# Kernel optimization log

Measured on AMD Instinct MI355X. Metric: run time of the kernel, lower is better.

## Reference

```python
import math
import jax, jax.numpy as jnp
from jax import lax
import numpy as np

D_MODEL = 2048
BATCH = 4
SEQ = 2048
DEPTH = 2

GRID_W = 64
CTX_LEN = 256
N_MOD = 6
SSM_WIDTH = D_MODEL // 2
SSM_GROUP = 16
SSM_GROUPS = SSM_WIDTH // SSM_GROUP
SSM_STATE = 64
DT_MIN = 0.001
DT_MAX = 0.1
NA_HEADS = 16
NA_HEAD_DIM = 64
NA_WIDTH = NA_HEADS * NA_HEAD_DIM
WIN_R = 8
WIN_C = 16
ROPE_BASE = 10000.0
D_FF = 4 * D_MODEL
NORM_EPS = 1e-6
PROJ_WIDTH = SSM_WIDTH + 3 * NA_WIDTH + 2 * D_MODEL


def rms_norm(x, g):
    xf = x.astype(jnp.float32)
    y = xf * lax.rsqrt(jnp.mean(xf * xf, axis=-1, keepdims=True) + NORM_EPS)
    return (y * g.astype(jnp.float32)).astype(x.dtype)


def modulate(x, shift, scale):
    return x * (1.0 + scale) + shift


def axial_rope(x, rows, cols):
    nf = NA_HEAD_DIM // 4
    half = NA_HEAD_DIM // 2
    inv = ROPE_BASE ** (-jnp.arange(nf, dtype=jnp.float32) / nf)

    def rot(xp, pos):
        ang = pos.astype(jnp.float32)[:, None] * inv
        cos = jnp.cos(ang)[None, :, None, :]
        sin = jnp.sin(ang)[None, :, None, :]
        x1, x2 = xp[..., :nf], xp[..., nf:]
        return jnp.concatenate([x1 * cos - x2 * sin, x1 * sin + x2 * cos], axis=-1)

    xf = x.astype(jnp.float32)
    out = jnp.concatenate([rot(xf[..., :half], rows), rot(xf[..., half:], cols)], axis=-1)
    return out.astype(x.dtype)


def s5_discretise(lam_re, lam_im, log_dt, b_re, b_im):
    lam = lax.complex(lam_re.astype(jnp.float32), lam_im.astype(jnp.float32))
    dt = jnp.exp(log_dt.astype(jnp.float32))[:, None]
    lam_bar = jnp.exp(lam * dt)
    b = lax.complex(b_re.astype(jnp.float32), b_im.astype(jnp.float32))
    b_bar = ((lam_bar - 1.0) / lam)[..., None] * b
    return lam_bar, b_bar


def _lin_comb(e_i, e_j):
    a_i, b_i = e_i
    a_j, b_j = e_j
    return a_j * a_i, a_j * b_i + b_j


def s5_scan(u, lam_bar, b_bar, s0, reverse):
    bu = jnp.einsum('gpc,btgc->btgp', b_bar, u.astype(jnp.complex64))
    if s0 is not None:
        first = -1 if reverse else 0
        bu = bu.at[:, first].add(lam_bar * s0)
    a = jnp.broadcast_to(lam_bar, bu.shape)
    _, states = lax.associative_scan(_lin_comb, (a, bu), axis=1, reverse=reverse)
    return states


def s5_readout(states, c_re, c_im):
    cmat = lax.complex(c_re.astype(jnp.float32), c_im.astype(jnp.float32))
    return jnp.real(jnp.einsum('gcp,btgp->btgc', cmat, states))


def s5_mixer(u_lat, u_ctx, lam_re, lam_im, log_dt, b_re, b_im, c_re, c_im, d_skip, with_ctx_out):
    bsz, t_len, _ = u_lat.shape
    c_len = u_ctx.shape[1]
    ul = u_lat.astype(jnp.float32).reshape(bsz, t_len, SSM_GROUPS, SSM_GROUP)
    uc = u_ctx.astype(jnp.float32).reshape(bsz, c_len, SSM_GROUPS, SSM_GROUP)
    dg = d_skip.astype(jnp.float32).reshape(SSM_GROUPS, SSM_GROUP)
    y_lat = ul * dg
    y_ctx = uc * dg
    for dirn, reverse in ((0, False), (1, True)):
        lam_bar, b_bar = s5_discretise(lam_re[dirn], lam_im[dirn], log_dt[dirn], b_re[dirn], b_im[dirn])
        st_ctx = s5_scan(uc, lam_bar, b_bar, None, reverse)
        s0 = st_ctx[:, 0] if reverse else st_ctx[:, -1]
        st_lat = s5_scan(ul, lam_bar, b_bar, s0, reverse)
        y_lat = y_lat + s5_readout(st_lat, c_re[dirn], c_im[dirn])
        if with_ctx_out:
            y_ctx = y_ctx + s5_readout(st_ctx, c_re[dirn], c_im[dirn])
    y_lat = y_lat.reshape(bsz, t_len, SSM_WIDTH).astype(u_lat.dtype)
    y_ctx = y_ctx.reshape(bsz, c_len, SSM_WIDTH).astype(u_ctx.dtype)
    return y_lat, y_ctx


def s5_glu(y, w_val, w_glu):
    a = jax.nn.gelu(y)
    return (a @ w_val) * jax.nn.sigmoid(a @ w_glu)


def neighbourhood_attention(q, k, v, k_ctx, v_ctx, rpb):
    bsz, t_len, n_h, dh = q.shape
    rows = t_len // GRID_W
    kr = min(WIN_R, rows)
    kc = min(WIN_C, GRID_W)
    nk = kr * kc
    qg = q.reshape(bsz, rows, GRID_W, n_h, dh)
    kg = k.reshape(bsz, rows, GRID_W, n_h, dh)
    vg = v.reshape(bsz, rows, GRID_W, n_h, dh)
    cols = np.arange(GRID_W)
    c0 = np.clip(cols - kc // 2, 0, GRID_W - kc)
    col_idx = c0[:, None] + np.arange(kc)[None, :]
    col_off = col_idx - cols[:, None] + (WIN_C - 1)
    bias_c = rpb.astype(jnp.float32)[:, :, col_off]
    scale = dh ** -0.5

    def one_row(r):
        r0 = jnp.clip(r - kr // 2, 0, rows - kr)
        q_r = lax.dynamic_index_in_dim(qg, r, axis=1, keepdims=False)
        k_rows = lax.dynamic_slice_in_dim(kg, r0, kr, axis=1)
        v_rows = lax.dynamic_slice_in_dim(vg, r0, kr, axis=1)
        k_win = k_rows[:, :, col_idx].transpose(0, 2, 1, 3, 4, 5).reshape(bsz, GRID_W, nk, n_h, dh)
        v_win = v_rows[:, :, col_idx].transpose(0, 2, 1, 3, 4, 5).reshape(bsz, GRID_W, nk, n_h, dh)
        row_off = r0 + jnp.arange(kr) - r + (WIN_R - 1)
        bias = jnp.take(bias_c, row_off, axis=1)
        bias = bias.transpose(0, 2, 1, 3).reshape(n_h, GRID_W, nk)
        s_loc = jnp.einsum('bwhd,bwkhd->bhwk', q_r, k_win).astype(jnp.float32) * scale + bias
        s_ctx = jnp.einsum('bwhd,blhd->bhwl', q_r, k_ctx).astype(jnp.float32) * scale
        p = jax.nn.softmax(jnp.concatenate([s_loc, s_ctx], axis=-1), axis=-1).astype(v.dtype)
        return (jnp.einsum('bhwk,bwkhd->bwhd', p[..., :nk], v_win)
                + jnp.einsum('bhwl,blhd->bwhd', p[..., nk:], v_ctx))

    out = lax.map(one_row, jnp.arange(rows))
    return out.transpose(1, 0, 2, 3, 4).reshape(bsz, t_len, n_h * dh)


def context_attention(q, k, v):
    s = jnp.einsum('blhd,bmhd->bhlm', q, k).astype(jnp.float32) * (NA_HEAD_DIM ** -0.5)
    p = jax.nn.softmax(s, axis=-1).astype(v.dtype)
    o = jnp.einsum('bhlm,bmhd->blhd', p, v)
    return o.reshape(q.shape[0], q.shape[1], NA_WIDTH)


def mixer_sublayer(h, hc, w_in, lam_re, lam_im, log_dt, b_re, b_im, c_re, c_im, d_skip,
                   w_ssm_val, w_ssm_glu, rpb, w_na_proj, w_out, with_ctx_out):
    bsz, t_len, _ = h.shape
    c_len = hc.shape[1]
    s1 = SSM_WIDTH
    s2 = s1 + NA_WIDTH
    s3 = s2 + NA_WIDTH
    s4 = s3 + NA_WIDTH
    s5 = s4 + D_MODEL
    proj = h @ w_in
    projc = hc @ w_in
    u, q, k, v, g_s, g_n = (proj[..., :s1], proj[..., s1:s2], proj[..., s2:s3],
                            proj[..., s3:s4], proj[..., s4:s5], proj[..., s5:])
    uc, qc, kc_, vc, g_sc, g_nc = (projc[..., :s1], projc[..., s1:s2], projc[..., s2:s3],
                                   projc[..., s3:s4], projc[..., s4:s5], projc[..., s5:])
    y_s, y_sc = s5_mixer(u, uc, lam_re, lam_im, log_dt, b_re, b_im, c_re, c_im, d_skip, with_ctx_out)
    br_s = s5_glu(y_s, w_ssm_val, w_ssm_glu)
    pos = jnp.arange(t_len)
    rows_pos, cols_pos = pos // GRID_W, pos % GRID_W
    qh = axial_rope(q.reshape(bsz, t_len, NA_HEADS, NA_HEAD_DIM), rows_pos, cols_pos)
    kh = axial_rope(k.reshape(bsz, t_len, NA_HEADS, NA_HEAD_DIM), rows_pos, cols_pos)
    vh = v.reshape(bsz, t_len, NA_HEADS, NA_HEAD_DIM)
    kch = kc_.reshape(bsz, c_len, NA_HEADS, NA_HEAD_DIM)
    vch = vc.reshape(bsz, c_len, NA_HEADS, NA_HEAD_DIM)
    br_n = neighbourhood_attention(qh, kh, vh, kch, vch, rpb) @ w_na_proj
    out = (jax.nn.sigmoid(g_s) * br_s + jax.nn.sigmoid(g_n) * br_n) @ w_out
    if not with_ctx_out:
        return out, None
    br_sc = s5_glu(y_sc, w_ssm_val, w_ssm_glu)
    qch = qc.reshape(bsz, c_len, NA_HEADS, NA_HEAD_DIM)
    br_nc = context_attention(qch, kch, vch) @ w_na_proj
    outc = (jax.nn.sigmoid(g_sc) * br_sc + jax.nn.sigmoid(g_nc) * br_nc) @ w_out
    return out, outc


def sq_relu_mlp(h, w_fc1, w_fc2):
    a = jax.nn.relu(h @ w_fc1)
    return (a * a) @ w_fc2


def setup_inputs(seed: int = 0) -> dict:
    key = jax.random.key(seed)
    ks = jax.random.split(key, 32)
    f32 = jnp.float32
    G, P, CG = SSM_GROUPS, SSM_STATE, SSM_GROUP

    def nrm(k, shape, std):
        return jax.random.normal(k, shape, f32) * std

    n_idx = jnp.arange(P, dtype=f32)
    return {
        "x": nrm(ks[0], (BATCH, SEQ, D_MODEL), 1.0),
        "c": nrm(ks[1], (BATCH, D_MODEL), 1.0),
        "ctx": nrm(ks[2], (BATCH, CTX_LEN, D_MODEL), 1.0),
        "c_ctx": nrm(ks[3], (D_MODEL,), 1.0),
        "w_mod": nrm(ks[4], (DEPTH, D_MODEL, N_MOD * D_MODEL), 0.5 * D_MODEL ** -0.5),
        "b_mod": nrm(ks[5], (DEPTH, N_MOD * D_MODEL), 0.02),
        "g_pre_mix": 1.0 + nrm(ks[6], (DEPTH, D_MODEL), 0.02),
        "g_post_mix": 1.0 + nrm(ks[7], (DEPTH, D_MODEL), 0.02),
        "g_pre_mlp": 1.0 + nrm(ks[8], (DEPTH, D_MODEL), 0.02),
        "g_post_mlp": 1.0 + nrm(ks[9], (DEPTH, D_MODEL), 0.02),
        "w_in": nrm(ks[10], (DEPTH, D_MODEL, PROJ_WIDTH), D_MODEL ** -0.5),
        "ssm_lam_re": -0.5 + nrm(ks[11], (DEPTH, 2, G, P), 0.01),
        "ssm_lam_im": math.pi * n_idx + nrm(ks[12], (DEPTH, 2, G, P), 0.01),
        "ssm_log_dt": jax.random.uniform(ks[13], (DEPTH, 2, G), f32, math.log(DT_MIN), math.log(DT_MAX)),
        "ssm_b_re": nrm(ks[14], (DEPTH, 2, G, P, CG), (2 * CG) ** -0.5),
        "ssm_b_im": nrm(ks[15], (DEPTH, 2, G, P, CG), (2 * CG) ** -0.5),
        "ssm_c_re": nrm(ks[16], (DEPTH, 2, G, CG, P), (2 * P) ** -0.5),
        "ssm_c_im": nrm(ks[17], (DEPTH, 2, G, CG, P), (2 * P) ** -0.5),
        "ssm_d": nrm(ks[18], (DEPTH, SSM_WIDTH), 0.5),
        "w_ssm_val": nrm(ks[19], (DEPTH, SSM_WIDTH, D_MODEL), SSM_WIDTH ** -0.5),
        "w_ssm_glu": nrm(ks[20], (DEPTH, SSM_WIDTH, D_MODEL), SSM_WIDTH ** -0.5),
        "na_rpb": nrm(ks[21], (DEPTH, NA_HEADS, 2 * WIN_R - 1, 2 * WIN_C - 1), 0.1),
        "w_na_proj": nrm(ks[22], (DEPTH, NA_WIDTH, D_MODEL), NA_WIDTH ** -0.5),
        "w_out": nrm(ks[23], (DEPTH, D_MODEL, D_MODEL), D_MODEL ** -0.5),
        "w_fc1": nrm(ks[24], (DEPTH, D_MODEL, D_FF), D_MODEL ** -0.5),
        "w_fc2": nrm(ks[25], (DEPTH, D_FF, D_MODEL), D_FF ** -0.5),
    }


def reference(x, c, ctx, c_ctx, w_mod, b_mod, g_pre_mix, g_post_mix, g_pre_mlp, g_post_mlp, w_in,
              ssm_lam_re, ssm_lam_im, ssm_log_dt, ssm_b_re, ssm_b_im, ssm_c_re, ssm_c_im, ssm_d,
              w_ssm_val, w_ssm_glu, na_rpb, w_na_proj, w_out, w_fc1, w_fc2):
    xc = ctx
    for l in range(DEPTH):
        with_ctx_out = l < DEPTH - 1
        mod = jax.nn.silu(c) @ w_mod[l] + b_mod[l]
        sh1, sc1, gt1, sh2, sc2, gt2 = [m[:, None, :] for m in jnp.split(mod, N_MOD, axis=-1)]
        modc = jax.nn.silu(c_ctx) @ w_mod[l] + b_mod[l]
# ... rest of the reference not shown
```

## Files before the change

### kernel.hip

```cpp
#include <hip/hip_runtime.h>
#include <cstdio>
#include <cstdint>
#ifndef MK_PER_PHASE
#define MK_PER_PHASE 0
#endif
namespace pg8 {
#define PG8_LAS __attribute__((address_space(3)))
typedef unsigned short bf16_t;
typedef short bf16x8 __attribute__((ext_vector_type(8)));
typedef float f32x4 __attribute__((ext_vector_type(4)));
typedef unsigned u32x4 __attribute__((ext_vector_type(4)));
constexpr int BM = 256, BK = 64, HALF = 128, HTB = HALF * BK * 2  , STAGE_BYTES = 8 * HTB, NXCD = 8, WGM = 8;

__host__ __device__ __forceinline__ int lds_byte(int r, int c) { const int st = (r >> 4) * 2 + (c >> 5), rr = r & 15, cc = c & 31, ob = rr * 64 + cc * 2; return st * 1024 + (ob ^ (((ob >> 9) & 1) << 5)); }
__host__ __device__ __forceinline__ void stage_rc(int b, int& R, int& C) { const int st = b / 1024, sb = b % 1024, swz = sb ^ (((sb >> 9) & 1) << 5); R = (st >> 1) * 16 + swz / 64; C = (st & 1) * 32 + (swz % 64) / 2; }
__host__ __device__ __forceinline__ int perm32(int rho) { const int n = rho >> 4, i = rho & 15; return 8 * (i >> 2) + 4 * n + (i & 3); }

struct Unit { int pm, pn, nt, ks; };
struct Gemm { const bf16_t* A; const bf16_t* Bt; int M, N, K; };

struct StaticOrder {
    int nM, nN, nwg, G, c;
    __host__ __device__ void init(int M, int N, int G_, int c_) { nM = M / BM; nN = N / BM; nwg = nM * nN; G = G_; c = c_; }
    __host__ __device__ __forceinline__ bool next(int i, Unit& u, int ntdef) const {
        u.nt = ntdef; u.ks = 0; u.pm = 0; u.pn = 0;
        const long L = (long)i * G + c; if (L >= nwg) return false;
        int wgid = (int)L; { const int q = nwg / NXCD, r = nwg % NXCD, xcd = wgid % NXCD, off = wgid / NXCD; wgid = (xcd < r ? xcd * (q + 1) : r * (q + 1) + (xcd - r) * q) + off; }
        const int nig = WGM * nN, gid = wgid / nig, fm = gid * WGM, gsz = (nM - fm) < WGM ? (nM - fm) : WGM;
        u.pm = fm + ((wgid % nig) % gsz); u.pn = (wgid % nig) / gsz; return true;
    }
    __device__ __forceinline__ void a_ready(const Unit&) const {}
    __device__ __forceinline__ void done(const Unit&) const {}
};


__device__ __forceinline__ unsigned cvt_pk_bf16(float lo, float hi) { unsigned r; asm volatile("v_cvt_pk_bf16_f32 %0, %1, %2" : "=v"(r) : "v"(lo), "v"(hi)); return r; }
typedef unsigned u32x2 __attribute__((ext_vector_type(2)));
__device__ __forceinline__ float sigm(float x) { return __builtin_amdgcn_rcpf(1.0f + __builtin_amdgcn_exp2f(-1.4426950408889634f * x)); }
__device__ __forceinline__ float bflo(unsigned w) { return __uint_as_float(w << 16); }
__device__ __forceinline__ float bfhi(unsigned w) { return __uint_as_float(w & 0xffff0000u); }
__device__ __forceinline__ u32x2 pack4(f32x4 v) { u32x2 w; w.x = cvt_pk_bf16(v[0], v[1]); w.y = cvt_pk_bf16(v[2], v[3]); return w; }

constexpr float QSCALE = 0.125f * 1.4426950408889634f;

struct EpiIn {
    static constexpr bool PERM = false, AFTER_DRAIN = false;
    bf16_t *U, *Q, *Kb, *VTl, *VTc, *GS, *GN; const float* rope;
    __device__ __forceinline__ void operator()(const f32x4 (&acc)[2][2][4][2], const Unit& u, int wr, int wc, int fr, int fq) const {
        const int pn = u.pn; const bool lat = u.pm < 32;
        const int row0 = u.pm * BM + wr * 64 + fr;
        if (pn < 4 || pn >= 16) {
            bf16_t* base; int ld, colt; bool sg;
            if (pn < 4) { base = U; ld = 1024; colt = pn * 256; sg = false; }
            else if (pn < 24) { base = GS; ld = 2048; colt = (pn - 16) * 256; sg = true; }
            else { base = GN; ld = 2048; colt = (pn - 24) * 256; sg = true; }
// ... 54 lines not shown
#pragma unroll
            for (int m = 0; m < 4; ++m) { const size_t off = (size_t)(row0 + ai * HALF + m * 16) * 2048 + L0;
#pragma unroll
                for (int bj = 0; bj < 2; ++bj) { const f32x4 val = acc[ai][bj][m][0], glu = acc[ai][bj][m][1]; const u32x2 g = *(const u32x2*)(GS + off + bj * 64); f32x4 t;
                    t[0] = bflo(g.x) * val[0] * sigm(glu[0]); t[1] = bfhi(g.x) * val[1] * sigm(glu[1]); t[2] = bflo(g.y) * val[2] * sigm(glu[2]); t[3] = bfhi(g.y) * val[3] * sigm(glu[3]);
                    *(u32x2*)(T1 + off + bj * 64) = pack4(t); } }
    }
};
struct EpiD2 {
    static constexpr bool PERM = true, AFTER_DRAIN = false;
    const bf16_t* GN; bf16_t* TM;
    __device__ __forceinline__ void operator()(const f32x4 (&acc)[2][2][4][2], const Unit& u, int wr, int wc, int fr, int fq) const {
        const int row0 = u.pm * BM + wr * 64 + fr, col0 = u.pn * BM + wc * 32 + 8 * fq;
#pragma unroll
        for (int ai = 0; ai < 2; ++ai)
#pragma unroll
            for (int m = 0; m < 4; ++m) { const size_t off = (size_t)(row0 + ai * HALF + m * 16) * 2048 + col0;
#pragma unroll
                for (int bj = 0; bj < 2; ++bj) { const f32x4 v0 = acc[ai][bj][m][0], v1 = acc[ai][bj][m][1];
                    const u32x4 t = *(const u32x4*)(TM + off + bj * HALF), g = *(const u32x4*)(GN + off + bj * HALF); u32x4 w;
                    w.x = cvt_pk_bf16(bflo(t.x) + bflo(g.x) * v0[0], bfhi(t.x) + bfhi(g.x) * v0[1]); w.y = cvt_pk_bf16(bflo(t.y) + bflo(g.y) * v0[2], bfhi(t.y) + bfhi(g.y) * v0[3]);
                    w.z = cvt_pk_bf16(bflo(t.z) + bflo(g.z) * v1[0], bfhi(t.z) + bfhi(g.z) * v1[1]); w.w = cvt_pk_bf16(bflo(t.w) + bflo(g.w) * v1[2], bfhi(t.w) + bfhi(g.w) * v1[3]);
                    *(u32x4*)(TM + off + bj * HALF) = w; } }
    }
};
struct EpiF32 {
    static constexpr bool PERM = false, AFTER_DRAIN = false;
    float* O; int ldc;
    __device__ __forceinline__ void operator()(const f32x4 (&acc)[2][2][4][2], const Unit& u, int wr, int wc, int fr, int fq) const {
        const int row0 = u.pm * BM + wr * 64 + fr, col0 = u.pn * BM + wc * 32 + 4 * fq;
#pragma unroll
        for (int ai = 0; ai < 2; ++ai)
#pragma unroll
            for (int m = 0; m < 4; ++m) { float* rowp = O + (size_t)(row0 + ai * HALF + m * 16) * ldc + col0;
#pragma unroll
                for (int bj = 0; bj < 2; ++bj)
#pragma unroll
                    for (int n = 0; n < 2; ++n) *(f32x4*)(rowp + bj * HALF + n * 16) = acc[ai][bj][m][n]; }
    }
};
struct EpiF32S {
    static constexpr bool PERM = true, AFTER_DRAIN = false;
    bf16_t* O; bf16_t* SL;
    __device__ __forceinline__ void operator()(const f32x4 (&acc)[2][2][4][2], const Unit& u, int wr, int wc, int fr, int fq) const {
        const int row0 = u.pm * BM + wr * 64 + fr, col0 = u.pn * BM + wc * 32 + 8 * fq;
        if (u.pm < 32) {
// ... 122 lines not shown
            PG8_WAIT_V(8); PG8_WAIT_L(0); PG8_BAR; PG8_MMA(0, 0, At, B0); PG8_MMA(0, 1, At, B1); PG8_BAR; PG8_SCHED;
            PG8_LDA(At, 1, 1); PG8_STAGE(PG8_SB(1, 0), b3, voffB); PG8_STAGE(PG8_SB(1, 1), b3 + hstep, voffB); PG8_STAGE(PG8_SA(1, 0), a3, voffA);
            PG8_WAIT_V(8); PG8_WAIT_L(0); PG8_BAR; PG8_MMA(1, 0, At, B0); PG8_MMA(1, 1, At, B1); PG8_BAR; PG8_SCHED;
            } else {
            PG8_LDB(B0, 0, 0); PG8_SCHED; PG8_LDA(At, 0, 0); PG8_STAGE(PG8_SA(1, 1), a1 + hstep, voffA);
            PG8_WAIT_L(8); PG8_BAR; PG8_WAIT_L(0); PG8_MMA(0, 0, At, B0); PG8_BAR; PG8_SCHED;
            PG8_LDB(B1, 0, 1); PG8_STAGE(PG8_SB(0, 0), b2, voffB);
            PG8_BAR; PG8_WAIT_L(0); PG8_MMA(0, 1, At, B1); PG8_BAR;
            PG8_LDA(At, 0, 1); PG8_STAGE(PG8_SA(0, 0), a2, voffA);
            PG8_BAR; PG8_WAIT_L(0); PG8_MMA(1, 0, At, B0); PG8_BAR; PG8_SCHED;
            PG8_STAGE(PG8_SB(0, 1), b2 + hstep, voffB);
            PG8_WAIT_V(6); PG8_BAR; PG8_MMA(1, 1, At, B1); PG8_BAR;
            PG8_LDB(B0, 1, 0); PG8_SCHED; PG8_LDA(At, 1, 0); PG8_STAGE(PG8_SA(0, 1), a2 + hstep, voffA);
            PG8_WAIT_L(8); PG8_BAR; PG8_WAIT_L(0); PG8_MMA(0, 0, At, B0); PG8_BAR; PG8_SCHED;
            PG8_LDB(B1, 1, 1); PG8_STAGE(PG8_SB(1, 0), b3, voffB);
            PG8_BAR; PG8_WAIT_L(0); PG8_MMA(0, 1, At, B1); PG8_BAR;
            PG8_LDA(At, 1, 1); PG8_STAGE(PG8_SA(1, 0), a3, voffA);
            PG8_BAR; PG8_WAIT_L(0); PG8_MMA(1, 0, At, B0); PG8_BAR; PG8_SCHED;
            PG8_STAGE(PG8_SB(1, 1), b3 + hstep, voffB);
            PG8_WAIT_V(6); PG8_BAR; PG8_MMA(1, 1, At, B1); PG8_BAR;
            }
        }
        if constexpr (ALIGN_EPI) { if (wr == 0) PG8_BAR; }
        if constexpr (!Epi::AFTER_DRAIN) { E(acc, cur, wr, wc, fr, fq); S.done(cur); }
        if (!has_next) break;
#pragma unroll
        for (int a = 0; a < 2; ++a)
#pragma unroll
            for (int b = 0; b < 2; ++b)
#pragma unroll
                for (int m = 0; m < 4; ++m)
#pragma unroll
                    for (int n = 0; n < 2; ++n) acc[a][b][m][n] = (f32x4){0.f, 0.f, 0.f, 0.f};
        cur = nxt; cA = nA; cB = nB; ++ui;
        if constexpr (ALIGN_EPI) { if (wr == 1) PG8_BAR; }
    }
    PG8_WAIT_V(0);
    if constexpr (!ALIGN_EPI) { if (wr == 0) PG8_BAR; }
    PG8_BAR;
    if constexpr (Epi::AFTER_DRAIN) { E.fused(acc, cur, wr, wc, fr, fq, lds, wid, lane); S.done(cur); }
#undef PG8_SA
#undef PG8_SB
#undef PG8_STAGE
#undef PG8_LDA
#undef PG8_LDB
#undef PG8_MMA
#undef PG8_WAIT_V
#undef PG8_WAIT_L
#undef PG8_BAR
#undef PG8_SCHED
}
}

constexpr int NWAVES = 8;
constexpr int DM = 2048, NB = 4, SEQ = 2048, CTX = 256, DEPTH = 2, NHEAD = 16, HD = 64, GRIDW = 64, NMOD = 6;
constexpr int RL = NB * SEQ, RC = NB * CTX, RT = RL + RC;
constexpr int SSMW = 1024, NAW = 1024, PW = 8192, DFF = 8192, SG = 64, SP = 64, SC = 16;
constexpr float NORM_EPS = 1e-6f;
constexpr float LOG2E = 1.4426950408889634f;

constexpr size_t MiB = 1u << 20;
constexpr size_t WS_CTL = 0, CTL_ZERO_BYTES = 1 * MiB;
constexpr size_t WS_MOD = 1 * MiB;
constexpr size_t WS_ROPE = 1 * MiB + 512 * 1024;
constexpr size_t WS_W = 2 * MiB, W_LAYER = 116 * MiB;
constexpr size_t WO_IN = 0, WO_VG = 32 * MiB, WO_NA = 40 * MiB, WO_OUT = 44 * MiB, WO_FC1 = 52 * MiB, WO_FC2 = 84 * MiB;
constexpr size_t WS_XA = 234 * MiB;
constexpr size_t WS_H = 306 * MiB;
constexpr size_t WS_PROJ = 342 * MiB;
constexpr size_t PO_U = 0, PO_Q = 18 * MiB, PO_K = 36 * MiB, PO_VTL = 54 * MiB, PO_VTC = 70 * MiB, PO_GS = 72 * MiB, PO_GN = 108 * MiB;
constexpr size_t WS_ACT = 486 * MiB;
constexpr size_t WS_ATT = 504 * MiB;
constexpr size_t WS_TM = 522 * MiB;
constexpr size_t WS_OUT = 558 * MiB;
constexpr size_t WS_SLAB = 630 * MiB;
constexpr size_t WS_END = 694 * MiB;
constexpr int CW_BAR = 4096;

constexpr int RING_BYTES = 131072, MISC_OFF = RING_BYTES + 320, LDS_BYTES = 147456;
constexpr int SCAN_LDS = 17408;
#define GAS __attribute__((address_space(1)))
#define LAS __attribute__((address_space(3)))
typedef unsigned short bf16;
typedef unsigned v4u __attribute__((ext_vector_type(4)));
typedef unsigned v2u __attribute__((ext_vector_type(2)));
typedef float f32x4 __attribute__((ext_vector_type(4)));
typedef float f32x16 __attribute__((ext_vector_type(16)));
typedef short bf16x8 __attribute__((ext_vector_type(8)));
typedef GAS unsigned gu32;
#define RLX_AGENT __ATOMIC_RELAXED, __HIP_MEMORY_SCOPE_AGENT
#define LDS_WAIT() asm volatile("s_waitcnt lgkmcnt(0)" ::: "memory")
#define VM_WAIT() asm volatile("s_waitcnt vmcnt(0)" ::: "memory")
__device__ __forceinline__ unsigned f2bf(float f) { unsigned u = __builtin_bit_cast(unsigned, f); return (u + 0x7fffu + ((u >> 16) & 1u)) >> 16; }
__device__ __forceinline__ unsigned pk2(float lo, float hi) { return f2bf(lo) | (f2bf(hi) << 16); }
__device__ __forceinline__ float bf2f(bf16 v) { return __uint_as_float((unsigned)v << 16); }
__device__ __forceinline__ float wave_sum(float v) {
#pragma unroll
    for (int o = 1; o < 64; o <<= 1) v += __shfl_xor(v, o);
    return v;
}
#define XB_TMO      128
#define XB_XCNT(j)  (256  + 64 * (j))
#define XB_XSUB(j)  (1280 + 64 * (j))
#define XB_XGEN(j)  (2304 + 64 * (j))
#define XB_TOP      3328
#define XB_TOPGEN   3392
#define XCD_BAR_WORDS 3456
#define XB_SPIN_CAP (1u << 18)

__device__ __forceinline__ unsigned xb_ld(unsigned* p)              { return __hip_atomic_load(p, __ATOMIC_RELAXED, __HIP_MEMORY_SCOPE_AGENT); }
__device__ __forceinline__ unsigned xb_add(unsigned* p, unsigned v) { return __hip_atomic_fetch_add(p, v, __ATOMIC_RELAXED, __HIP_MEMORY_SCOPE_AGENT); }
__device__ __forceinline__ unsigned xb_xcc_id() { return (unsigned)__builtin_amdgcn_s_getreg((3 << 11) | 20) & 0xFu; }
#define XB_SPIN(cond, bar) do { unsigned _sp = 0; while (cond) { __builtin_amdgcn_s_sleep(1); \
    if ((++_sp & 255u) == 0u) { if (xb_ld(&(bar)[XB_TMO])) break; if (_sp > XB_SPIN_CAP) { atomicAdd(&(bar)[XB_TMO], 1u); break; } } } } while (0)

struct XcdBarrier {
    unsigned* bar; unsigned x;
    volatile LAS unsigned* st;
};

__device__ __forceinline__ XcdBarrier xcd_barrier_post(unsigned* bar, volatile LAS unsigned* st) {
    XcdBarrier b; b.bar = bar; b.x = xb_xcc_id(); b.st = st;
    if (threadIdx.x == 0) (void)xb_add(&bar[XB_XCNT(b.x)], 1u);
    return b;
}
__device__ __forceinline__ void xcd_barrier_complete(unsigned* bar, unsigned x, unsigned& nloc, unsigned& nx) {
    const unsigned G = gridDim.x * gridDim.y * gridDim.z;
    unsigned sum, cnt, mine, sp = 0u;
    for (;;) {
        sum = 0u; cnt = 0u; mine = 0u;
#pragma unroll
        for (unsigned j = 0; j < 16; ++j) { const unsigned c = xb_ld(&bar[XB_XCNT(j)]); sum += c; cnt += (c > 0u) ? 1u : 0u; mine = (j == x) ? c : mine; }
        if (sum == G) break;
        __builtin_amdgcn_s_sleep(1);
        if ((++sp & 255u) == 0u) { if (xb_ld(&bar[XB_TMO])) break; if (sp > XB_SPIN_CAP) { atomicAdd(&bar[XB_TMO], 1u); break; } }
    }
    nloc = mine > 0u ? mine : 1u; nx = cnt > 0u ? cnt : 1u;
}

__device__ __forceinline__ void xcd_barrier(const XcdBarrier& b) {
    asm volatile("s_waitcnt vmcnt(0)" ::: "memory");
    __syncthreads();
    if (threadIdx.x == 0) {
        unsigned* bar = b.bar;
        __builtin_amdgcn_s_waitcnt(0);
        unsigned nloc = b.st[0], nx = b.st[1];
// ... 383 lines not shown
          att_compute(F, qf, o0, o1, mrun, lrun, loc, colb1, rowb); }
    }
    const float inv = 1.0f / (lrun + __shfl_xor(lrun, 32));
    bf16* op = P.O + (size_t)qrow * 1024 + h * 64 + 4 * hh;
#pragma unroll
    for (int g4 = 0; g4 < 4; ++g4) {
        v2u w0, w1; w0.x = pg8::cvt_pk_bf16(o0[4 * g4] * inv, o0[4 * g4 + 1] * inv); w0.y = pg8::cvt_pk_bf16(o0[4 * g4 + 2] * inv, o0[4 * g4 + 3] * inv);
        w1.x = pg8::cvt_pk_bf16(o1[4 * g4] * inv, o1[4 * g4 + 1] * inv); w1.y = pg8::cvt_pk_bf16(o1[4 * g4 + 2] * inv, o1[4 * g4 + 3] * inv);
        *(v2u*)(op + 8 * g4) = w0; *(v2u*)(op + 32 + 8 * g4) = w1; }
}

#ifndef REPEAT_MASK
#define REPEAT_MASK 0
#endif
#ifndef PROBE_SCAN_REP
#define PROBE_SCAN_REP 1
#endif
#ifndef PROBE_ATT_REP
#define PROBE_ATT_REP 1
#endif
#ifndef PHASE_MASK
#define PHASE_MASK 2047
#endif
constexpr int NPH = 2 + 9 * DEPTH;
struct Args { const float* in[26]; float* out; unsigned char* ws; int ph_lo, ph_hi, use_bar, pad; };
typedef const __attribute__((address_space(4))) Args* KArgs;
#define KARGS(ka) KArgs ka = (KArgs)__builtin_amdgcn_kernarg_segment_ptr(); asm volatile("" : "+s"(ka))

constexpr int I_IN = (DM / 64) * (PW / 32), I_VG = (SSMW / 64) * (DM / 32), I_NA = (NAW / 64) * (DM / 32), I_OUT = (DM / 64) * (DM / 32), I_F1 = (DM / 64) * (DFF / 32), I_F2 = (DFF / 64) * (DM / 32);
constexpr int I_MIX = I_IN + 2 * I_VG + I_NA + I_OUT, I_LAYER = I_MIX + I_F1 + I_F2;
__device__ __forceinline__ void conv_item(KArgs ka, unsigned char* ws, int l, int r, LAS float* scr, int lane) {
    unsigned char* wb = ws + WS_W + (size_t)l * W_LAYER;
    const float* src; int K, N, mode; size_t wo;
    if (r < I_IN) { src = ka->in[10] + (size_t)l * DM * PW; K = DM; N = PW; mode = 0; wo = WO_IN; }
    else if ((r -= I_IN) < I_VG) { src = ka->in[19] + (size_t)l * SSMW * DM; K = SSMW; N = DM; mode = 1; wo = WO_VG; }
    else if ((r -= I_VG) < I_VG) { src = ka->in[20] + (size_t)l * SSMW * DM; K = SSMW; N = DM; mode = 2; wo = WO_VG; }
    else if ((r -= I_VG) < I_NA) { src = ka->in[22] + (size_t)l * NAW * DM; K = NAW; N = DM; mode = 0; wo = WO_NA; }
    else if ((r -= I_NA) < I_OUT) { src = ka->in[23] + (size_t)l * DM * DM; K = DM; N = DM; mode = 0; wo = WO_OUT; }
    else if ((r -= I_OUT) < I_F1) { src = ka->in[24] + (size_t)l * DM * DFF; K = DM; N = DFF; mode = 0; wo = WO_FC1; }
    else { r -= I_F1; src = ka->in[25] + (size_t)l * DFF * DM; K = DFF; N = DM; mode = 0; wo = WO_FC2; }
    p0_transpose_item(src, K, N, (bf16*)(wb + wo), mode, scr, r, lane);
}

__device__ __forceinline__ void mod_gemv_items(KArgs ka, unsigned char* ws, LAS unsigned char* lds, int tid, int lane, int wave, int it0, int it1, int step) {
        {
            const float* c_in = ka->in[1]; const float* cctx_in = ka->in[3]; const float* w_mod = ka->in[4]; const float* b_mod = ka->in[5]; float* MOD = (float*)(ws + WS_MOD);
            LAS float* SIL = (LAS float*)(lds + 71680); LAS float* PART = (LAS float*)(lds + 112640);
            for (int i = tid; i < 5 * DM; i += NWAVES * 64) { const int r = i >> 11, k = i & 2047; const float v = r < 4 ? c_in[r * DM + k] : cctx_in[k]; SIL[i] = v / (1.0f + expf(-v)); }
            __syncthreads();
            for (int it = it0; it < it1; it += step) {
                const int l = it / 192, jn = it % 192, col = jn * 64 + lane, k0 = wave * 256;
                const float* W = w_mod + (size_t)l * DM * (NMOD * DM) + (size_t)k0 * (NMOD * DM) + col;
                float a0 = 0.f, a1 = 0.f, a2 = 0.f, a3 = 0.f, a4 = 0.f;
#pragma unroll 4
                for (int kk = 0; kk < 256; kk += 4) {
                    const float w0 = W[(size_t)(kk + 0) * (NMOD * DM)], w1 = W[(size_t)(kk + 1) * (NMOD * DM)], w2 = W[(size_t)(kk + 2) * (NMOD * DM)], w3 = W[(size_t)(kk + 3) * (NMOD * DM)];
                    const f32x4 s0 = *(const LAS f32x4*)(SIL + 0 * DM + k0 + kk), s1 = *(const LAS f32x4*)(SIL + 1 * DM + k0 + kk), s2 = *(const LAS f32x4*)(SIL + 2 * DM + k0 + kk),
                                s3 = *(const LAS f32x4*)(SIL + 3 * DM + k0 + kk), s4 = *(const LAS f32x4*)(SIL + 4 * DM + k0 + kk);
                    a0 += s0.x * w0 + s0.y * w1 + s0.z * w2 + s0.w * w3; a1 += s1.x * w0 + s1.y * w1 + s1.z * w2 + s1.w * w3; a2 += s2.x * w0 + s2.y * w1 + s2.z * w2 + s2.w * w3;
                    a3 += s3.x * w0 + s3.y * w1 + s3.z * w2 + s3.w * w3; a4 += s4.x * w0 + s4.y * w1 + s4.z * w2 + s4.w * w3;
                }
                PART[(wave * 5 + 0) * 64 + lane] = a0; PART[(wave * 5 + 1) * 64 + lane] = a1; PART[(wave * 5 + 2) * 64 + lane] = a2; PART[(wave * 5 + 3) * 64 + lane] = a3; PART[(wave * 5 + 4) * 64 + lane] = a4;
                __syncthreads();
                if (wave < 5) { float s = b_mod[l * (NMOD * DM) + col];
#pragma unroll
                    for (int w = 0; w < 8; ++w) s += PART[(w * 5 + wave) * 64 + lane];
                    const int kidx = jn >> 5, c = col & (DM - 1);
                    if (kidx == 1) s = ka->in[6][l * DM + c] * (1.0f + s); else if (kidx == 2) s *= ka->in[7][l * DM + c];
                    else if (kidx == 4) s = ka->in[8][l * DM + c] * (1.0f + s); else if (kidx == 5) s *= ka->in[9][l * DM + c];
                    MOD[(size_t)(l * 5 + wave) * (NMOD * DM) + col] = s; }
                __syncthreads();
            }
        }
}
#define IDLE_COPY(nun, cl, lo_, hi_) do { const int first_ = (nun) % G; if (first_ != 0 && bx >= first_) { const int nid_ = G - first_, j_ = bx - first_, per_ = ((hi_) - (lo_) + nid_ - 1) / nid_; \
        const int a_ = (lo_) + j_ * per_, b_ = (a_ + per_ < (hi_)) ? a_ + per_ : (hi_); LAS float* scr_ = (LAS float*)(lds + wave * 8704); \
        for (int it_ = a_ + wave; it_ < b_; it_ += NWAVES) conv_item(ka, ws, cl, it_, scr_, lane); } } while (0)
__global__ void __launch_bounds__(NWAVES * 64, 2) mega_fwd(Args args_unused) {
    extern __shared__ __attribute__((aligned(16))) unsigned char lds_raw[];
    LAS unsigned char* lds = (LAS unsigned char*)lds_raw;
    const int tid0 = threadIdx.x, wave = __builtin_amdgcn_readfirstlane(tid0 >> 6);
    const int G = gridDim.x, bx = blockIdx.x;
    const int vcu = (G % 8 == 0) ? (bx % 8) * (G / 8) + bx / 8 : bx;
    const int gw = vcu * NWAVES + wave, NGW = G * NWAVES;
    for (int u = tid0; u < (LDS_BYTES - RING_BYTES) / 4; u += NWAVES * 64) ((LAS unsigned*)(lds + RING_BYTES))[u] = 0u;
    __syncthreads();
    int lo, hi, use_bar;
    { KARGS(ka); lo = ka->ph_lo; hi = ka->ph_hi; use_bar = ka->use_bar;
      if (use_bar) (void)xcd_barrier_post((unsigned*)(ka->ws + WS_CTL) + CW_BAR, (volatile LAS unsigned*)(lds + MISC_OFF) + 8); }
    for (int ph = lo; ph < hi; ++ph) {
    const int l = ph >= 2 ? (ph - 2) / 9 : 0, pk = ph >= 2 ? (ph - 2) % 9 : -1; const bool last = (l == DEPTH - 1);
    const int Mrows = last ? RL : RT;
    const int pbit = ph == 0 ? 512 : (ph == 1 ? 1024 : (1 << pk)); const int nrep = (REPEAT_MASK & pbit) ? 2 : 1;
    for (int rep = 0; rep < nrep; ++rep) {
    int tid = threadIdx.x; asm volatile("" : "+v"(tid)); const int lane = tid & 63;
    if (ph == 0 && (PHASE_MASK & 512)) {
        KARGS(ka); unsigned char* ws = ka->ws;
        {
            mod_gemv_items(ka, ws, lds, tid, lane, wave, bx, 64, G);
            float* ROPE = (float*)(ws + WS_ROPE);
            if (bx == G - 1) for (int i = tid; i < 64 * 16; i += NWAVES * 64) { const int pos = i >> 4, f = i & 15; const float inv = powf(10000.0f, -(float)f / 16.0f); const float ang = (float)pos * inv;
                float sn, cs; sincosf(ang, &sn, &cs); ROPE[2 * i] = cs; ROPE[2 * i + 1] = sn; }
        }
        LAS float* scr = (LAS float*)(lds + wave * 8704);
        for (int it = gw; it < I_IN + 2 * I_VG; it += NGW) conv_item(ka, ws, 0, it, scr, lane);
    }
    else if (ph == 1 && (PHASE_MASK & 1024)) {
        KARGS(ka); unsigned char* ws = ka->ws; const float* x_in = ka->in[0]; const float* ctx_in = ka->in[2];
        const float* MOD = (const float*)(ws + WS_MOD); bf16* H = (bf16*)(ws + WS_H);
        rowpass_pipe<false, 0, true>(lane, gw, NGW, RL, x_in, false, nullptr, nullptr, H, nullptr, MOD, 1, 0, -1);
        rowpass_pipe<false, 0, true>(lane, (gw & 1) ? RC : (gw >> 1), NGW / 2, RC, ctx_in, false, nullptr, nullptr, H + (size_t)RL * DM, nullptr, MOD, 1, 0, 4);
    }
    else {
        if (pk == 0 && (PHASE_MASK & 1)) {
            KARGS(ka); unsigned char* ws = ka->ws; unsigned char* wb = ws + WS_W + (size_t)l * W_LAYER; unsigned char* pj = ws + WS_PROJ;
            pg8::Gemm g{(const bf16*)(ws + WS_H), (const bf16*)(wb + WO_IN), RT, PW, DM};
            pg8::EpiIn E{(bf16*)(pj + PO_U), (bf16*)(pj + PO_Q), (bf16*)(pj + PO_K), (bf16*)(pj + PO_VTL), (bf16*)(pj + PO_VTC), (bf16*)(pj + PO_GS), (bf16*)(pj + PO_GN), (const float*)(ws + WS_ROPE)};
            if (!last) { pg8::StaticOrder S; S.init(RT, PW, G, bx); pg8::gemm_phase<pg8::EpiIn, pg8::StaticOrder, true, true>(lds, g, S, E); IDLE_COPY((RT / 256) * (PW / 256), 0, I_MIX, I_LAYER); }
            else { pg8::OrderL1In S; S.init(RL, PW, G, bx); pg8::gemm_phase<pg8::EpiIn, pg8::OrderL1In, true, true>(lds, g, S, E); IDLE_COPY((RL / 256) * (PW / 256) + 48, 1, I_MIX, I_LAYER); }
        }
        else if (pk == 1 && (PHASE_MASK & 2)) {
            KARGS(ka); unsigned char* ws = ka->ws; unsigned char* pj = ws + WS_PROJ;
            const ScanPtrs SPp{ka->in[11], ka->in[12], ka->in[13], ka->in[14], ka->in[15], ka->in[16], ka->in[17], ka->in[18], (const bf16*)(pj + PO_U), (float*)(ws + WS_OUT), (bf16*)(ws + WS_ACT)};
            LAS unsigned* flagb = (LAS unsigned*)(lds + MISC_OFF) + 16;
            if (tid < 320) flagb[tid] = 0u;
            if (tid == 0) ((LAS unsigned*)(lds + MISC_OFF))[12] = 0u;
            LDS_WAIT(); __syncthreads();
            LAS unsigned* cctr = (LAS unsigned*)(lds + MISC_OFF) + 12;
// ... 16 lines not shown
                    const int ncl = last ? 4 : 8; int cpair = bx, citer = 0, cli = wave - 2;
                    for (int q = slot; ; q += nslot) {
                        const bool have = q < nq;
                        if (have) { const int pid = xg * 8 + q / ipp, w = q % ipp;
                            att_item(w < 64 ? pid * 64 + w : 4096 + pid * 8 + (w - 64), l, AP, tile, btab, tab_head, lane); }
                        while (cpair < NB * SG) {
                            if (cli >= ncl) { cli = wave - 2; cpair += G; ++citer; continue; }
                            const int cfc = last ? 18 + cli : (cli < 4 ? cli : 14 + cli);
                            volatile LAS unsigned* flags = (volatile LAS unsigned*)(flagb + (citer & 7) * 40);
                            if (flags[cfc] < 2u) { if (have) break;
                                unsigned spins = 0; while (flags[cfc] < 2u && ++spins < (1u << 24)) __builtin_amdgcn_s_sleep(8); }
                            asm volatile("" ::: "memory");
                            scan_combine(SPp, l, cpair >> 6, cpair & 63, cfc, lane);
                            cli += 6;
                        }
                        if (!have) break;
                    }
                }
            }
            __syncthreads();
        }
        else if (pk == 2 && (PHASE_MASK & 4)) {
            KARGS(ka); unsigned char* ws = ka->ws; unsigned char* wb = ws + WS_W + (size_t)l * W_LAYER;
            pg8::Gemm g{(const bf16*)(ws + WS_ACT), (const bf16*)(wb + WO_VG), Mrows, 2 * DM, SSMW}; pg8::StaticOrder S; S.init(Mrows, 2 * DM, G, bx);
            pg8::EpiD1 E{(const bf16*)(ws + WS_PROJ + PO_GS), (bf16*)(ws + WS_TM)};
            pg8::gemm_phase<pg8::EpiD1, pg8::StaticOrder, true, true>(lds, g, S, E);
            if (!last) { const int first = ((Mrows / 256) * (2 * DM / 256)) % G;
                if (first != 0 && bx >= first) mod_gemv_items(ka, ws, lds, tid, lane, wave, 192 + bx - first, 2 * 192, G - first); else if (first == 0) mod_gemv_items(ka, ws, lds, tid, lane, wave, 192 + bx, 2 * 192, G);
                if (first != 0) IDLE_COPY((Mrows / 256) * (2 * DM / 256), 0, I_IN + 2 * I_VG, I_IN + 2 * I_VG + I_NA);
                else { LAS float* scr = (LAS float*)(lds + wave * 8704); for (int it = I_IN + 2 * I_VG + gw; it < I_IN + 2 * I_VG + I_NA; it += NGW) conv_item(ka, ws, 0, it, scr, lane); } }
        }
        else if (pk == 3 && (PHASE_MASK & 8)) {
            KARGS(ka); unsigned char* ws = ka->ws; unsigned char* wb = ws + WS_W + (size_t)l * W_LAYER;
            pg8::Gemm g{(const bf16*)(ws + WS_ATT), (const bf16*)(wb + WO_NA), Mrows, DM, NAW}; pg8::StaticOrder S; S.init(Mrows, DM, G, bx);
            pg8::EpiD2 E{(const bf16*)(ws + WS_PROJ + PO_GN), (bf16*)(ws + WS_TM)};
            pg8::gemm_phase<pg8::EpiD2, pg8::StaticOrder, true, true>(lds, g, S, E);
            if (!last) { const int first = ((Mrows / 256) * (DM / 256)) % G;
                if (first != 0 && bx >= first) mod_gemv_items(ka, ws, lds, tid, lane, wave, 64 + bx - first, 192, G - first); else if (first == 0) mod_gemv_items(ka, ws, lds, tid, lane, wave, 64 + bx, 192, G);
                if (first != 0) IDLE_COPY((Mrows / 256) * (DM / 256), 0, I_IN + 2 * I_VG + I_NA, I_MIX);
                else { LAS float* scr = (LAS float*)(lds + wave * 8704); for (int it = I_IN + 2 * I_VG + I_NA + gw; it < I_MIX; it += NGW) conv_item(ka, ws, 0, it, scr, lane); } }
        }
        else if (pk == 4 && (PHASE_MASK & 16)) {
            KARGS(ka); unsigned char* ws = ka->ws; unsigned char* wb = ws + WS_W + (size_t)l * W_LAYER;
            pg8::Gemm g{(const bf16*)(ws + WS_TM), (const bf16*)(wb + WO_OUT), Mrows, DM, DM}; pg8::OrderSplitCtx S; S.init(RL, DM, G, bx); S.ksl = DM / 64 / 8; S.nctx = last ? 0 : 256;
            pg8::EpiF32S E{(bf16*)(ws + WS_OUT), (bf16*)(ws + WS_SLAB)};
            pg8::gemm_phase<pg8::EpiF32S, pg8::OrderSplitCtx, true, true>(lds, g, S, E);
        }
        else if ((pk == 5 && (PHASE_MASK & 32)) || (pk == 8 && (PHASE_MASK & 256))) {
            KARGS(ka); unsigned char* ws = ka->ws; const bool r2 = pk == 8;
            const float* mdl = (const float*)(ws + WS_MOD) + (size_t)(l * 5) * (NMOD * DM); const float* modg = mdl + (r2 ? 5 : 2) * DM;
            const float* modh = r2 ? mdl + (size_t)5 * (NMOD * DM) : mdl; const int kss = r2 ? 1 : 4, ksh = r2 ? 0 : 3;
            bf16* H = (bf16*)(ws + WS_H); bf16* XA = (bf16*)(ws + WS_XA); const bool xf = !r2 && l == 0;
            if (!last) rowpass_ctx8((LAS float*)(lds + MISC_OFF + 4096), lane, wave, vcu, G, xf ? (const void*)ka->in[2] : (const void*)(XA + (size_t)RL * DM), !xf, (const bf16*)(ws + WS_SLAB), XA + (size_t)RL * DM, H + (size_t)RL * DM,
                                    modg + (size_t)4 * (NMOD * DM), modh + (size_t)4 * (NMOD * DM) + kss * DM, modh + (size_t)4 * (NMOD * DM) + ksh * DM);
            if (!(r2 && last)) rowpass_pipe<true, 2, true>(lane, gw, NGW, RL, xf ? (const void*)ka->in[0] : (const void*)XA, !xf, (const bf16*)(ws + WS_OUT), XA, H, modg, modh, kss, ksh, -1);
            else rowpass_pipe<true, 1, false>(lane, gw, NGW, RL, XA, true, (const bf16*)(ws + WS_OUT), ka->out, nullptr, modg, nullptr, 0, 0, -1);
        }
        else if (pk == 6 && (PHASE_MASK & 64)) {
            KARGS(ka); unsigned char* ws = ka->ws; unsigned char* wb = ws + WS_W + (size_t)l * W_LAYER;
            pg8::Gemm g{(const bf16*)(ws + WS_H), (const bf16*)(wb + WO_FC1), Mrows, DFF, DM}; pg8::StaticOrder S; S.init(Mrows, DFF, G, bx);
            pg8::EpiRelu2 E{(bf16*)(ws + WS_PROJ), DFF};
            pg8::gemm_phase<pg8::EpiRelu2, pg8::StaticOrder, true, true>(lds, g, S, E);
            if (!last) IDLE_COPY((RT / 256) * (DFF / 256), 1, 0, I_MIX);
// ... 39 lines not shown
```

Before: 2.457 ms.

## Fuse S5 GLU and attention projection GEMMs into one phase with tile counters

Merges the two mixer-branch GEMM phases (S5 value/GLU projection and neighbourhood-attention output projection) into one persistent phase. Tiles are ordered per XCD, and the attention-projection epilogue spins on per-tile atomic counters until the matching S5 tiles have written the merge buffer. This removes one grid-wide barrier per layer. The modulation GEMV leftovers now go through an atomic work queue, and more weight conversion is moved into phase 0. It adds spin-wait and ordering risk, including a bounded spin that could read stale data if it times out.

```diff
diff --git a/kernel.hip b/kernel.hip
--- a/kernel.hip
+++ b/kernel.hip
@@ -30,7 +30,7 @@
         u.pm = fm + ((wgid % nig) % gsz); u.pn = (wgid % nig) / gsz; return true;
     }
     __device__ __forceinline__ void a_ready(const Unit&) const {}
-    __device__ __forceinline__ void done(const Unit&) const {}
+    __device__ __forceinline__ void done(const Unit&, int) const {}
 };
 
 
@@ -131,6 +131,65 @@
                     w.x = cvt_pk_bf16(bflo(t.x) + bflo(g.x) * v0[0], bfhi(t.x) + bfhi(g.x) * v0[1]); w.y = cvt_pk_bf16(bflo(t.y) + bflo(g.y) * v0[2], bfhi(t.y) + bfhi(g.y) * v0[3]);
                     w.z = cvt_pk_bf16(bflo(t.z) + bflo(g.z) * v1[0], bfhi(t.z) + bfhi(g.z) * v1[1]); w.w = cvt_pk_bf16(bflo(t.w) + bflo(g.w) * v1[2], bfhi(t.w) + bfhi(g.w) * v1[3]);
                     *(u32x4*)(TM + off + bj * HALF) = w; } }
+    }
+};
+struct EpiD12 {
+    static constexpr bool PERM = false, AFTER_DRAIN = false;
+    const bf16_t* GS; const bf16_t* GN; bf16_t* TM; unsigned* ctr;
+    __device__ __forceinline__ void operator()(const f32x4 (&acc)[2][2][4][2], const Unit& u, int wr, int wc, int fr, int fq) const {
+        if (u.pn < 16) {
+            const int row0 = u.pm * BM + wr * 64 + fr, L0 = u.pn * 128 + wc * 16 + 4 * fq;
+#pragma unroll
+            for (int ai = 0; ai < 2; ++ai)
+#pragma unroll
+                for (int m = 0; m < 4; ++m) { const size_t off = (size_t)(row0 + ai * HALF + m * 16) * 2048 + L0;
+#pragma unroll
+                    for (int bj = 0; bj < 2; ++bj) { const f32x4 val = acc[ai][bj][m][0], glu = acc[ai][bj][m][1]; const u32x2 g = *(const u32x2*)(GS + off + bj * 64); f32x4 t;
+                        t[0] = bflo(g.x) * val[0] * sigm(glu[0]); t[1] = bfhi(g.x) * val[1] * sigm(glu[1]); t[2] = bflo(g.y) * val[2] * sigm(glu[2]); t[3] = bfhi(g.y) * val[3] * sigm(glu[3]);
+                        *(u32x2*)(TM + off + bj * 64) = pack4(t); } }
+        } else {
+            const int pm = u.pm - 36, pn = u.pn - 16;
+            if (fr == 0 && fq == 0) { unsigned spins = 0; while (__hip_atomic_load(ctr + pm * 8 + pn, __ATOMIC_RELAXED, __HIP_MEMORY_SCOPE_AGENT) < 16u && ++spins < (1u << 22)) __builtin_amdgcn_s_sleep(4); }
+            asm volatile("" ::: "memory");
+            const int row0 = pm * BM + wr * 64 + fr, col0 = pn * BM + wc * 32 + 4 * fq;
+#pragma unroll
+            for (int ai = 0; ai < 2; ++ai)
+#pragma unroll
+                for (int m = 0; m < 4; ++m) { const size_t off = (size_t)(row0 + ai * HALF + m * 16) * 2048 + col0;
+#pragma unroll
+                    for (int bj = 0; bj < 2; ++bj)
+#pragma unroll
+                        for (int n = 0; n < 2; ++n) { const f32x4 v = acc[ai][bj][m][n]; const size_t o2 = off + bj * HALF + n * 16;
+                            const u32x2 t = *(const u32x2*)(TM + o2), g = *(const u32x2*)(GN + o2); u32x2 w;
+                            w.x = cvt_pk_bf16(bflo(t.x) + bflo(g.x) * v[0], bfhi(t.x) + bfhi(g.x) * v[1]); w.y = cvt_pk_bf16(bflo(t.y) + bflo(g.y) * v[2], bfhi(t.y) + bfhi(g.y) * v[3]);
+                            *(u32x2*)(TM + o2) = w; } }
+        }
+    }
+};
+struct OrderD12 {
+    int nM, k, npop, r, n, total, blocked, nctx1, cnt; unsigned* ctr;
+    __device__ __forceinline__ void init(int M, int k_, int npop_, int r_, int n_) { nM = M / BM; k = k_; npop = npop_; r = r_; n = n_;
+        blocked = (npop == 8 && (nM == 32 || nM == 36)) ? 1 : 0; nctx1 = nM == 36 ? 8 : 0;
+        const int T = nM * 8; cnt = k < T ? (T - k + npop - 1) / npop : 0; total = blocked ? 96 + nctx1 + (nctx1 >> 1) : 3 * cnt; }
+    __device__ __forceinline__ bool next(int i, Unit& u, int ntdef) const {
+        u.nt = ntdef; u.ks = 0; u.pm = 0; u.pn = 0;
+        const long sL = (long)i * n + r; if (sL >= total) return false;
+        const int sq = (int)sL;
+        if (blocked) {
+            if (sq < 64) { const int w = sq & 31; u.pm = 4 * k + (w & 3); u.pn = (sq >> 5) * 8 + (w >> 2); }
+            else if (sq < 64 + nctx1) { u.pm = 32 + (k >> 1); u.pn = (k & 1) * 8 + (sq - 64); }
+            else if (sq < 96 + nctx1) { const int w = sq - 64 - nctx1; u.pm = 36 + 4 * k + (w & 3); u.pn = 16 + (w >> 2); }
+            else { u.pm = 36 + 32 + (k >> 1); u.pn = 16 + (k & 1) * 4 + (sq - 96 - nctx1); }
+        } else {
+            const bool d1 = sq < 2 * cnt; const int j = d1 ? (sq >> 1) : (sq - 2 * cnt), t = k + j * npop, pm = t % nM, pn = t / nM;
+            if (d1) { u.pm = pm; u.pn = 2 * pn + (sq & 1); } else { u.pm = 36 + pm; u.pn = 16 + pn; }
+        }
+        return true;
+    }
+    __device__ __forceinline__ void a_ready(const Unit&) const {}
+    __device__ __forceinline__ void done(const Unit& u, int lane) const {
+        if (u.pn < 16) { asm volatile("s_waitcnt vmcnt(0)" ::: "memory");
+            if (lane == 0) (void)__hip_atomic_fetch_add(ctr + u.pm * 8 + (u.pn >> 1), 1u, __ATOMIC_RELAXED, __HIP_MEMORY_SCOPE_AGENT); }
     }
 };
 struct EpiF32 {
@@ -299,7 +358,7 @@
             }
         }
         if constexpr (ALIGN_EPI) { if (wr == 0) PG8_BAR; }
-        if constexpr (!Epi::AFTER_DRAIN) { E(acc, cur, wr, wc, fr, fq); S.done(cur); }
+        if constexpr (!Epi::AFTER_DRAIN) { E(acc, cur, wr, wc, fr, fq); S.done(cur, lane); }
         if (!has_next) break;
 #pragma unroll
         for (int a = 0; a < 2; ++a)
@@ -315,7 +374,7 @@
     PG8_WAIT_V(0);
     if constexpr (!ALIGN_EPI) { if (wr == 0) PG8_BAR; }
     PG8_BAR;
-    if constexpr (Epi::AFTER_DRAIN) { E.fused(acc, cur, wr, wc, fr, fq, lds, wid, lane); S.done(cur); }
+    if constexpr (Epi::AFTER_DRAIN) { E.fused(acc, cur, wr, wc, fr, fq, lds, wid, lane); S.done(cur, lane); }
 #undef PG8_SA
 #undef PG8_SB
 #undef PG8_STAGE
@@ -352,7 +411,7 @@
 constexpr size_t WS_OUT = 558 * MiB;
 constexpr size_t WS_SLAB = 630 * MiB;
 constexpr size_t WS_END = 694 * MiB;
-constexpr int CW_BAR = 4096;
+constexpr int CW_BAR = 4096, CW_D12 = 65536, CW_GQ = 69632;
 
 constexpr int RING_BYTES = 131072, MISC_OFF = RING_BYTES + 320, LDS_BYTES = 147456;
 constexpr int SCAN_LDS = 17408;
@@ -398,7 +457,7 @@
 
 __device__ __forceinline__ XcdBarrier xcd_barrier_post(unsigned* bar, volatile LAS unsigned* st) {
     XcdBarrier b; b.bar = bar; b.x = xb_xcc_id(); b.st = st;
-    if (threadIdx.x == 0) (void)xb_add(&bar[XB_XCNT(b.x)], 1u);
+    if (threadIdx.x == 0) st[2] = xb_add(&bar[XB_XCNT(b.x)], 1u);
     return b;
 }
 __device__ __forceinline__ void xcd_barrier_complete(unsigned* bar, unsigned x, unsigned& nloc, unsigned& nx) {
@@ -828,7 +887,7 @@
 #ifndef PHASE_MASK
 #define PHASE_MASK 2047
 #endif
-constexpr int NPH = 2 + 9 * DEPTH;
+constexpr int NPH = 2 + 8 * DEPTH;
 struct Args { const float* in[26]; float* out; unsigned char* ws; int ph_lo, ph_hi, use_bar, pad; };
 typedef const __attribute__((address_space(4))) Args* KArgs;
 #define KARGS(ka) KArgs ka = (KArgs)__builtin_amdgcn_kernarg_segment_ptr(); asm volatile("" : "+s"(ka))
@@ -848,14 +907,19 @@
     p0_transpose_item(src, K, N, (bf16*)(wb + wo), mode, scr, r, lane);
 }
 
-__device__ __forceinline__ void mod_gemv_items(KArgs ka, unsigned char* ws, LAS unsigned char* lds, int tid, int lane, int wave, int it0, int it1, int step) {
+__device__ __forceinline__ void mod_gemv_items(KArgs ka, unsigned char* ws, LAS unsigned char* lds, int tid, int lane, int wave, int it0, int it1, int step, unsigned* qctr, int skip_lo, int skip_n) {
         {
             const float* c_in = ka->in[1]; const float* cctx_in = ka->in[3]; const float* w_mod = ka->in[4]; const float* b_mod = ka->in[5]; float* MOD = (float*)(ws + WS_MOD);
             LAS float* SIL = (LAS float*)(lds + 71680); LAS float* PART = (LAS float*)(lds + 112640);
             for (int i = tid; i < 5 * DM; i += NWAVES * 64) { const int r = i >> 11, k = i & 2047; const float v = r < 4 ? c_in[r * DM + k] : cctx_in[k]; SIL[i] = v / (1.0f + expf(-v)); }
             __syncthreads();
-            for (int it = it0; it < it1; it += step) {
-                const int l = it / 192, jn = it % 192, col = jn * 64 + lane, k0 = wave * 256;
+            for (int it = it0; ; ) {
+                if (qctr) { LAS int* qs = (LAS int*)(lds + MISC_OFF + 4096 + 128);
+                    if (tid == 0) *qs = it0 + (int)__hip_atomic_fetch_add(qctr, 1u, __ATOMIC_RELAXED, __HIP_MEMORY_SCOPE_AGENT);
+                    LDS_WAIT(); __syncthreads(); it = __builtin_amdgcn_readfirstlane(*qs); }
+                if (it >= it1) break;
+                const int itm = it < skip_lo ? it : it + skip_n;
+                const int l = itm / 192, jn = itm % 192, col = jn * 64 + lane, k0 = wave * 256;
                 const float* W = w_mod + (size_t)l * DM * (NMOD * DM) + (size_t)k0 * (NMOD * DM) + col;
                 float a0 = 0.f, a1 = 0.f, a2 = 0.f, a3 = 0.f, a4 = 0.f;
 #pragma unroll 4
@@ -876,6 +940,7 @@
                     else if (kidx == 4) s = ka->in[8][l * DM + c] * (1.0f + s); else if (kidx == 5) s *= ka->in[9][l * DM + c];
                     MOD[(size_t)(l * 5 + wave) * (NMOD * DM) + col] = s; }
                 __syncthreads();
+                if (!qctr) it += step;
             }
         }
 }
@@ -895,7 +960,7 @@
     { KARGS(ka); lo = ka->ph_lo; hi = ka->ph_hi; use_bar = ka->use_bar;
       if (use_bar) (void)xcd_barrier_post((unsigned*)(ka->ws + WS_CTL) + CW_BAR, (volatile LAS unsigned*)(lds + MISC_OFF) + 8); }
     for (int ph = lo; ph < hi; ++ph) {
-    const int l = ph >= 2 ? (ph - 2) / 9 : 0, pk = ph >= 2 ? (ph - 2) % 9 : -1; const bool last = (l == DEPTH - 1);
+    const int l = ph >= 2 ? (ph - 2) / 8 : 0, pq = ph >= 2 ? (ph - 2) % 8 : -1, pk = pq < 3 ? pq : pq + 1; const bool last = (l == DEPTH - 1);
     const int Mrows = last ? RL : RT;
     const int pbit = ph == 0 ? 512 : (ph == 1 ? 1024 : (1 << pk)); const int nrep = (REPEAT_MASK & pbit) ? 2 : 1;
     for (int rep = 0; rep < nrep; ++rep) {
@@ -903,13 +968,13 @@
     if (ph == 0 && (PHASE_MASK & 512)) {
         KARGS(ka); unsigned char* ws = ka->ws;
         {
-            mod_gemv_items(ka, ws, lds, tid, lane, wave, bx, 64, G);
+            mod_gemv_items(ka, ws, lds, tid, lane, wave, bx, 224, G, nullptr, 192, 160);
             float* ROPE = (float*)(ws + WS_ROPE);
             if (bx == G - 1) for (int i = tid; i < 64 * 16; i += NWAVES * 64) { const int pos = i >> 4, f = i & 15; const float inv = powf(10000.0f, -(float)f / 16.0f); const float ang = (float)pos * inv;
                 float sn, cs; sincosf(ang, &sn, &cs); ROPE[2 * i] = cs; ROPE[2 * i + 1] = sn; }
         }
         LAS float* scr = (LAS float*)(lds + wave * 8704);
-        for (int it = gw; it < I_IN + 2 * I_VG; it += NGW) conv_item(ka, ws, 0, it, scr, lane);
+        for (int it = gw; it < I_MIX; it += NGW) conv_item(ka, ws, 0, it, scr, lane);
     }
     else if (ph == 1 && (PHASE_MASK & 1024)) {
         KARGS(ka); unsigned char* ws = ka->ws; const float* x_in = ka->in[0]; const float* ctx_in = ka->in[2];
@@ -972,23 +1037,18 @@
         }
         else if (pk == 2 && (PHASE_MASK & 4)) {
             KARGS(ka); unsigned char* ws = ka->ws; unsigned char* wb = ws + WS_W + (size_t)l * W_LAYER;
-            pg8::Gemm g{(const bf16*)(ws + WS_ACT), (const bf16*)(wb + WO_VG), Mrows, 2 * DM, SSMW}; pg8::StaticOrder S; S.init(Mrows, 2 * DM, G, bx);
-            pg8::EpiD1 E{(const bf16*)(ws + WS_PROJ + PO_GS), (bf16*)(ws + WS_TM)};
-            pg8::gemm_phase<pg8::EpiD1, pg8::StaticOrder, true, true>(lds, g, S, E);
-            if (!last) { const int first = ((Mrows / 256) * (2 * DM / 256)) % G;
-                if (first != 0 && bx >= first) mod_gemv_items(ka, ws, lds, tid, lane, wave, 192 + bx - first, 2 * 192, G - first); else if (first == 0) mod_gemv_items(ka, ws, lds, tid, lane, wave, 192 + bx, 2 * 192, G);
-                if (first != 0) IDLE_COPY((Mrows / 256) * (2 * DM / 256), 0, I_IN + 2 * I_VG, I_IN + 2 * I_VG + I_NA);
-                else { LAS float* scr = (LAS float*)(lds + wave * 8704); for (int it = I_IN + 2 * I_VG + gw; it < I_IN + 2 * I_VG + I_NA; it += NGW) conv_item(ka, ws, 0, it, scr, lane); } }
-        }
-        else if (pk == 3 && (PHASE_MASK & 8)) {
-            KARGS(ka); unsigned char* ws = ka->ws; unsigned char* wb = ws + WS_W + (size_t)l * W_LAYER;
-            pg8::Gemm g{(const bf16*)(ws + WS_ATT), (const bf16*)(wb + WO_NA), Mrows, DM, NAW}; pg8::StaticOrder S; S.init(Mrows, DM, G, bx);
-            pg8::EpiD2 E{(const bf16*)(ws + WS_PROJ + PO_GN), (bf16*)(ws + WS_TM)};
-            pg8::gemm_phase<pg8::EpiD2, pg8::StaticOrder, true, true>(lds, g, S, E);
-            if (!last) { const int first = ((Mrows / 256) * (DM / 256)) % G;
-                if (first != 0 && bx >= first) mod_gemv_items(ka, ws, lds, tid, lane, wave, 64 + bx - first, 192, G - first); else if (first == 0) mod_gemv_items(ka, ws, lds, tid, lane, wave, 64 + bx, 192, G);
-                if (first != 0) IDLE_COPY((Mrows / 256) * (DM / 256), 0, I_IN + 2 * I_VG + I_NA, I_MIX);
-                else { LAS float* scr = (LAS float*)(lds + wave * 8704); for (int it = I_IN + 2 * I_VG + I_NA + gw; it < I_MIX; it += NGW) conv_item(ka, ws, 0, it, scr, lane); } }
+            static_assert(WS_ATT == WS_ACT + (size_t)36 * 256 * SSMW * 2 && WO_NA == WO_VG + (size_t)16 * 256 * SSMW * 2, "att / w_na must follow act / w_vg directly");
+            pg8::Gemm g{(const bf16*)(ws + WS_ACT), (const bf16*)(wb + WO_VG), 2 * RT, 3 * DM, SSMW};
+            LAS unsigned* xi = (LAS unsigned*)(lds + MISC_OFF + 4096);
+            if (tid == 0) { unsigned* bar = (unsigned*)(ws + WS_CTL) + CW_BAR; const unsigned x = xb_xcc_id(); unsigned kk = 0u, np = 0u, nn = 1u;
+                for (unsigned j = 0; j < 16; ++j) { const unsigned c = xb_ld(&bar[XB_XCNT(j)]); np += (c > 0u) ? 1u : 0u; kk += (c > 0u && j < x) ? 1u : 0u; nn = (j == x && c > 0u) ? c : nn; }
+                xi[0] = kk; xi[1] = np > 0u ? np : 1u; xi[2] = nn; }
+            LDS_WAIT(); __syncthreads();
+            pg8::OrderD12 S; S.init(Mrows, __builtin_amdgcn_readfirstlane((int)xi[0]), __builtin_amdgcn_readfirstlane((int)xi[1]), __builtin_amdgcn_readfirstlane((int)((LAS unsigned*)(lds + MISC_OFF))[10]), __builtin_amdgcn_readfirstlane((int)xi[2]));
+            S.ctr = (unsigned*)(ws + WS_CTL) + CW_D12 + l * 512;
+            pg8::EpiD12 E{(const bf16*)(ws + WS_PROJ + PO_GS), (const bf16*)(ws + WS_PROJ + PO_GN), (bf16*)(ws + WS_TM), S.ctr};
+            pg8::gemm_phase<pg8::EpiD12, pg8::OrderD12, true, true>(lds, g, S, E);
+            if (!last) mod_gemv_items(ka, ws, lds, tid, lane, wave, 192, 352, 0, (unsigned*)(ws + WS_CTL) + CW_GQ, 1 << 30, 0);
         }
         else if (pk == 4 && (PHASE_MASK & 16)) {
             KARGS(ka); unsigned char* ws = ka->ws; unsigned char* wb = ws + WS_W + (size_t)l * W_LAYER;
```

After: 2.441 ms. About the same (-0.7%).
